# Kernel optimization log

Measured on AMD Instinct MI355X. Metric: run time of the kernel, lower is better.

## Reference

```python
import jax, jax.numpy as jnp
from jax import lax
import numpy as np

D_MODEL = 1024
BATCH = 16
SEQ = 256
DEPTH = 4
DEC_BATCH = 8
DEC_SEQ = 2048
PAST_LEN = 256

GRID_W = 64
N_EVEN = (DEPTH + 1) // 2
N_ODD = DEPTH // 2
D_FF = 4 * D_MODEL
EPS = 1e-6
ROPE_BASE = 10000.0
CHUNK = 64
Q_BLOCK = 128
H_A = 4
DK_A = 64
DV_A = 128
GATE_RANK = 16
GATE_NORM = 16.0
H_B = 4
DK_B = 64
DV_B = 128
H_C = 8
Q_LORA = 256
KV_LORA = 256
QK_NOPE = 128
QK_ROPE = 64
V_HEAD_C = 128
A_QK = H_A * DK_A
A_V = H_A * DV_A
B_QK = H_B * DK_B
B_V = H_B * DV_B
EVEN_SPLITS = (A_QK, A_QK, A_V, A_V, 2 * GATE_RANK, B_QK, B_QK, B_V, B_V)
EVEN_IN = 2 * A_QK + 2 * A_V + 2 * GATE_RANK + 2 * B_QK + 2 * B_V
EVEN_OUT = A_V + B_V
ODD_SPLITS = (Q_LORA, KV_LORA, QK_ROPE)
ODD_IN = Q_LORA + KV_LORA + QK_ROPE


def rms_norm(x, g=None):
    xf = x.astype(jnp.float32)
    y = xf * lax.rsqrt(jnp.mean(jnp.square(xf), axis=-1, keepdims=True) + EPS)
    if g is not None:
        y = y * g.astype(jnp.float32)
    return y.astype(x.dtype)


def split_cols(x, sizes):
    return jnp.split(x, np.cumsum(sizes)[:-1].tolist(), axis=-1)


def ada_mod(cond, w_ada, b_ada):
    m = jnp.einsum('bd,de->be', jax.nn.silu(cond), w_ada) + b_ada
    return jnp.split(m[:, None, :], 6, axis=-1)


def pre_norm_mod(x, g, shift, scale):
    return rms_norm(x, g) * (1.0 + scale) + shift


def post_norm_residual(x, y, g, gate):
    return x + gate * rms_norm(y, g)


def sq_relu_mlp(h, w1, w2):
    u = jax.nn.relu(jnp.einsum('bld,df->blf', h, w1))
    return jnp.einsum('blf,fd->bld', jnp.square(u), w2)


def axial_rope(rows, rot_dim):
    row = jnp.repeat(jnp.arange(rows), GRID_W).astype(jnp.float32)
    col = jnp.tile(jnp.arange(GRID_W), rows).astype(jnp.float32)
    n_freq = rot_dim // 4
    inv = ROPE_BASE ** (-jnp.arange(n_freq, dtype=jnp.float32) / n_freq)
    ang = jnp.concatenate([row[:, None] * inv, col[:, None] * inv], axis=-1)
    return jnp.cos(ang), jnp.sin(ang)


def apply_rope(x, cos, sin):
    half = x.shape[-1] // 2
    xf = x.astype(jnp.float32)
    x1, x2 = xf[..., :half], xf[..., half:]
    c, s = cos[None, :, None, :], sin[None, :, None, :]
    return jnp.concatenate([x1 * c - x2 * s, x1 * s + x2 * c], axis=-1).astype(x.dtype)


def chunked_gated_scan(q, k, v, log_a, s0):
    nb, L, H, _ = q.shape
    dv = v.shape[-1]
    n = L // CHUNK

    def to_chunks(t):
        t = t.astype(jnp.float32).reshape(nb, n, CHUNK, H, t.shape[-1])
        return jnp.transpose(t, (1, 0, 3, 2, 4))

    qc, kc, vc, gc = to_chunks(q), to_chunks(k), to_chunks(v), to_chunks(log_a)
    causal_in_chunk = jnp.tril(jnp.ones((CHUNK, CHUNK), dtype=bool))

    def step(S, inp):
        qi, ki, vi, gi = inp
        b = jnp.cumsum(gi, axis=2)
        b_last = b[:, :, -1:, :]
        q_dec = qi * jnp.exp(b)
        k_inv = ki * jnp.exp(-b)
        a = jnp.where(causal_in_chunk, jnp.einsum('bhik,bhjk->bhij', q_dec, k_inv), 0.0)
        o = jnp.einsum('bhik,bhkv->bhiv', q_dec, S) + jnp.einsum('bhij,bhjv->bhiv', a, vi)
        k_up = ki * jnp.exp(b_last - b)
        S_new = jnp.exp(b_last[:, :, 0, :])[..., None] * S + jnp.einsum('bhjk,bhjv->bhkv', k_up, vi)
        return S_new, o

    S_fin, oc = lax.scan(step, s0.astype(jnp.float32), (qc, kc, vc, gc))
    o = jnp.transpose(oc, (1, 0, 3, 2, 4)).reshape(nb, L, H, dv)
    return o.astype(q.dtype), S_fin


def bidir_scan(q, k, v, log_a_fwd, log_a_bwd, s_fwd, s_bwd):
    flip = lambda t: jnp.flip(t, axis=1)
    o_f, S_f = chunked_gated_scan(q, k, v, log_a_fwd, s_fwd)
    o_b, S_b = chunked_gated_scan(flip(q), flip(k), flip(v), flip(log_a_bwd), s_bwd)
    return o_f + flip(o_b), S_f, S_b


def even_mixer(h, w_in, w_gk2, b_gk2, gla_norm, ret_decay, w_out, s_gla, s_ret, rope):
    nb, L, _ = h.shape
    proj = jnp.einsum('bld,de->ble', h, w_in)
    qa, ka, va, ga, gk_lr, qb, kb, vb, gb = split_cols(proj, EVEN_SPLITS)
    qa = qa.reshape(nb, L, H_A, DK_A) * DK_A ** -0.5
    ka = ka.reshape(nb, L, H_A, DK_A)
    va = va.reshape(nb, L, H_A, DV_A)
    gate_pre = jnp.einsum('bldr,drk->bldk', gk_lr.reshape(nb, L, 2, GATE_RANK), w_gk2) + b_gk2
    log_a = (jax.nn.log_sigmoid(gate_pre.astype(jnp.float32)) / GATE_NORM).reshape(nb, L, 2, H_A, DK_A)
    o_a, sa_f, sa_b = bidir_scan(qa, ka, va, log_a[:, :, 0], log_a[:, :, 1], s_gla[:, 0], s_gla[:, 1])
    o_a = rms_norm(o_a, gla_norm).reshape(nb, L, A_V) * jax.nn.silu(ga)
    qb = qb.reshape(nb, L, H_B, DK_B)
    kb = kb.reshape(nb, L, H_B, DK_B) * DK_B ** -0.5
    vb = vb.reshape(nb, L, H_B, DV_B)
    if rope is not None:
        qb, kb = apply_rope(qb, *rope), apply_rope(kb, *rope)
    log_g = -jnp.exp(ret_decay.astype(jnp.float32))
    g_f = jnp.broadcast_to(log_g[0][:, None], (nb, L, H_B, DK_B))
    g_b = jnp.broadcast_to(log_g[1][:, None], (nb, L, H_B, DK_B))
    o_b, sb_f, sb_b = bidir_scan(qb, kb, vb, g_f, g_b, s_ret[:, 0], s_ret[:, 1])
    o_b = rms_norm(o_b).reshape(nb, L, B_V) * jax.nn.silu(gb)
    y = jnp.einsum('ble,ed->bld', jnp.concatenate([o_a, o_b], axis=-1), w_out)
    return y, jnp.stack([sa_f, sa_b], axis=1), jnp.stack([sb_f, sb_b], axis=1)


def blocked_attention(q, k, v):
    nb, Lq, H, dq = q.shape
    dv = v.shape[-1]
    scale = dq ** -0.5
    kf, vf = k.astype(jnp.float32), v.astype(jnp.float32)
    qblocks = jnp.moveaxis(q.reshape(nb, Lq // Q_BLOCK, Q_BLOCK, H, dq), 1, 0)

    def one_block(qi):
        s = jnp.einsum('bqhd,bkhd->bhqk', qi.astype(jnp.float32), kf) * scale
        p = jax.nn.softmax(s, axis=-1)
        return jnp.einsum('bhqk,bkhv->bqhv', p, vf).astype(q.dtype)

    out = lax.map(one_block, qblocks)
    return jnp.moveaxis(out, 0, 1).reshape(nb, Lq, H, dv)


def mla_expand(ckv, kpe, w_kv_b, rope):
    nb, L, _ = ckv.shape
    kv = jnp.einsum('blr,re->ble', ckv, w_kv_b).reshape(nb, L, H_C, QK_NOPE + V_HEAD_C)
    k_pe = kpe[:, :, None, :]
    if rope is not None:
        k_pe = apply_rope(k_pe, *rope)
    k = jnp.concatenate([kv[..., :QK_NOPE], jnp.broadcast_to(k_pe, (nb, L, H_C, QK_ROPE))], axis=-1)
    return k, kv[..., QK_NOPE:]


def mla_mixer(h, w_in, q_a_norm, w_q_b, kv_a_norm, w_kv_b, w_out, rope, ckv_ctx=None, kpe_ctx=None):
    nb, L, _ = h.shape
    q_lat, ckv, kpe = split_cols(jnp.einsum('bld,de->ble', h, w_in), ODD_SPLITS)
    q = jnp.einsum('blr,re->ble', rms_norm(q_lat, q_a_norm), w_q_b).reshape(nb, L, H_C, QK_NOPE + QK_ROPE)
    ckv = rms_norm(ckv, kv_a_norm)
    k, v = mla_expand(ckv, kpe, w_kv_b, rope)
    if rope is not None:
        q = jnp.concatenate([q[..., :QK_NOPE], apply_rope(q[..., QK_NOPE:], *rope)], axis=-1)
    if ckv_ctx is not None:
        k_c, v_c = mla_expand(ckv_ctx, kpe_ctx, w_kv_b, None)
        k = jnp.concatenate([k_c, k], axis=1)
        v = jnp.concatenate([v_c, v], axis=1)
    o = blocked_attention(q, k, v)
    y = jnp.einsum('ble,ed->bld', o.reshape(nb, L, H_C * V_HEAD_C), w_out)
    return y, ckv, kpe


def setup_inputs(seed: int = 0) -> dict:
    key = jax.random.key(seed)
    ks = iter(jax.random.split(key, 32))
    nrm = lambda shape, scale: jax.random.normal(next(ks), shape, jnp.float32) * scale
    gain = lambda shape: 1.0 + nrm(shape, 0.05)
    decay_init = jnp.log(-jnp.log1p(-(2.0 ** (-5.0 - jnp.arange(H_B, dtype=jnp.float32)))))
    return {
        'x_prompt': nrm((BATCH, SEQ, D_MODEL), 1.0),
        'x_sample': nrm((DEC_BATCH, DEC_SEQ, D_MODEL), 1.0),
        'cache_ckv': nrm((DEC_BATCH, N_ODD, PAST_LEN, KV_LORA), 1.0),
        'cache_kpe': nrm((DEC_BATCH, N_ODD, PAST_LEN, QK_ROPE), 1.0),
        'state_gla': nrm((DEC_BATCH, N_EVEN, 2, H_A, DK_A, DV_A), 1.0),
        'state_ret': nrm((DEC_BATCH, N_EVEN, 2, H_B, DK_B, DV_B), 1.0),
        'c': nrm((DEC_BATCH, D_MODEL), 1.0),
        'c_ctx': nrm((D_MODEL,), 1.0),
        'w_ada': nrm((DEPTH, D_MODEL, 6 * D_MODEL), 0.5 * D_MODEL ** -0.5),
        'b_ada': nrm((DEPTH, 6 * D_MODEL), 0.02),
        'norm_mix_pre': gain((DEPTH, D_MODEL)),
        'norm_mix_post': gain((DEPTH, D_MODEL)),
        'norm_mlp_pre': gain((DEPTH, D_MODEL)),
        'norm_mlp_post': gain((DEPTH, D_MODEL)),
        'w_in_even': nrm((N_EVEN, D_MODEL, EVEN_IN), D_MODEL ** -0.5),
        'w_gk2': nrm((N_EVEN, 2, GATE_RANK, A_QK), GATE_RANK ** -0.5),
        'b_gk2': nrm((N_EVEN, 2, A_QK), 0.1),
        'gla_norm': gain((N_EVEN, DV_A)),
        'ret_decay': decay_init + nrm((N_EVEN, 2, H_B), 0.05),
        'w_out_even': nrm((N_EVEN, EVEN_OUT, D_MODEL), EVEN_OUT ** -0.5),
        'w_in_odd': nrm((N_ODD, D_MODEL, ODD_IN), D_MODEL ** -0.5),
        'q_a_norm': gain((N_ODD, Q_LORA)),
        'w_q_b': nrm((N_ODD, Q_LORA, H_C * (QK_NOPE + QK_ROPE)), Q_LORA ** -0.5),
        'kv_a_norm': gain((N_ODD, KV_LORA)),
        'w_kv_b': nrm((N_ODD, KV_LORA, H_C * (QK_NOPE + V_HEAD_C)), KV_LORA ** -0.5),
        'w_out_odd': nrm((N_ODD, H_C * V_HEAD_C, D_MODEL), (H_C * V_HEAD_C) ** -0.5),
        'w_mlp1': nrm((DEPTH, D_MODEL, D_FF), D_MODEL ** -0.5),
        'w_mlp2': nrm((DEPTH, D_FF, D_MODEL), D_FF ** -0.5),
    }


def reference(x_prompt, x_sample, cache_ckv, cache_kpe, state_gla, state_ret, c, c_ctx,
              w_ada, b_ada, norm_mix_pre, norm_mix_post, norm_mlp_pre, norm_mlp_post,
              w_in_even, w_gk2, b_gk2, gla_norm, ret_decay, w_out_even,
              w_in_odd, q_a_norm, w_q_b, kv_a_norm, w_kv_b, w_out_odd,
              w_mlp1, w_mlp2):
    n_lat = x_sample.shape[1]
    rows = n_lat // GRID_W
    rope_ret = axial_rope(rows, DK_B)
    rope_mla = axial_rope(rows, QK_ROPE)
    nb_ctx = x_prompt.shape[0]
    zero_gla = jnp.zeros((nb_ctx, 2, H_A, DK_A, DV_A), jnp.float32)
    zero_ret = jnp.zeros((nb_ctx, 2, H_B, DK_B, DV_B), jnp.float32)

    xc, xl = x_prompt, x_sample
    new_ckv, new_kpe, new_gla, new_ret = [], [], [], []
    for l in range(DEPTH):
        i = l // 2
        sh1c, sc1c, gt1c, sh2c, sc2c, gt2c = ada_mod(c_ctx[None, :], w_ada[l], b_ada[l])
        sh1l, sc1l, gt1l, sh2l, sc2l, gt2l = ada_mod(c, w_ada[l], b_ada[l])
        hc = pre_norm_mod(xc, norm_mix_pre[l], sh1c, sc1c)
        hl = pre_norm_mod(xl, norm_mix_pre[l], sh1l, sc1l)
# ... rest of the reference not shown
```

## Files before the change

kernel.hip:

```cpp
#include <hip/hip_runtime.h>
#include <hip/hip_bf16.h>
#include <cstdio>
#include <cstdint>
namespace pg8 {
#define PG8_LAS __attribute__((address_space(3)))
typedef unsigned short bf16_t;
typedef short bf16x8 __attribute__((ext_vector_type(8)));
typedef float f32x4 __attribute__((ext_vector_type(4)));
typedef unsigned u32x4 __attribute__((ext_vector_type(4)));
constexpr int BM = 256, BK = 64, HALF = 128, HTB = HALF * BK * 2  , STAGE_BYTES = 8 * HTB, NXCD = 8, WGM = 8;

__host__ __device__ __forceinline__ int lds_byte(int r, int c) { const int st = (r >> 4) * 2 + (c >> 5), rr = r & 15, cc = c & 31, ob = rr * 64 + cc * 2; return st * 1024 + (ob ^ (((ob >> 9) & 1) << 5)); }
__host__ __device__ __forceinline__ void stage_rc(int b, int& R, int& C) { const int st = b / 1024, sb = b % 1024, swz = sb ^ (((sb >> 9) & 1) << 5); R = (st >> 1) * 16 + swz / 64; C = (st & 1) * 32 + (swz % 64) / 2; }
__host__ __device__ __forceinline__ int perm32(int rho) { const int n = rho >> 4, i = rho & 15; return 8 * (i >> 2) + 4 * n + (i & 3); }

struct Unit { int pm, pn, ks, kt0, nt; };
struct Gemm { const bf16_t* A; const bf16_t* Bt; int M, N, K; };

struct StaticOrder {
    int nM, nN, nwg, G, c, ntk;
    __host__ __device__ void init(int M, int N, int G_, int c_, int K) { nM = M / BM; nN = N / BM; nwg = nM * nN; G = G_; c = c_; ntk = K / BK; }
    __host__ __device__ bool next(int i, Unit& u) const {
        const long L = (long)i * G + c; if (L >= nwg) return false;
        int wgid = (int)L; { const int q = nwg / NXCD, r = nwg % NXCD, xcd = wgid % NXCD, off = wgid / NXCD; wgid = (xcd < r ? xcd * (q + 1) : r * (q + 1) + (xcd - r) * q) + off; }
        const int nig = WGM * nN, gid = wgid / nig, fm = gid * WGM, gsz = (nM - fm) < WGM ? (nM - fm) : WGM;
        u.pm = fm + ((wgid % nig) % gsz); u.pn = (wgid % nig) / gsz; u.ks = -1; u.kt0 = 0; u.nt = ntk; return true;
    }
    __device__ __forceinline__ void a_ready(const Unit&) const {}
    __device__ __forceinline__ void done(const Unit&) const {}
};


struct TailSplitOrder {
    int c, ntk, mode;
    __device__ void init(int c_, int K, int mode_) { c = c_; ntk = K / BK; mode = mode_; }
    __device__ __forceinline__ bool next(int i, Unit& u) const {
        const int xcd = c & 7, j = c >> 3;
        const int round = i + (mode == 2 ? 1 : 0); const bool tail = round != 0;
        u.pm = tail ? 64 + xcd * 2 + (j & 1) : xcd * 8 + (j & 7);
        u.pn = tail ? (j >> 1) & 3 : j >> 3;
        u.ks = tail ? j >> 3 : -1;
        u.nt = tail ? ntk >> 2 : ntk;
        u.kt0 = tail ? (j >> 3) * (ntk >> 2) : 0;
        return round == 0 ? mode != 2 : (round == 1 && mode != 1);
    }
    __device__ __forceinline__ void a_ready(const Unit&) const {}
    __device__ __forceinline__ void done(const Unit&) const {}
};

typedef float f32x2c_t __attribute__((ext_vector_type(2))); typedef __bf16 bf16x2c_t __attribute__((ext_vector_type(2)));
__device__ __forceinline__ unsigned cvt_pk_bf16(float lo, float hi) { f32x2c_t v = {lo, hi}; bf16x2c_t b = __builtin_convertvector(v, bf16x2c_t); return __builtin_bit_cast(unsigned, b); }

template <int ACT> struct EpiBf16 {
    static constexpr bool PERM = true, AFTER_DRAIN = false;
    bf16_t* O; int ldc;
    __device__ __forceinline__ void operator()(const f32x4 (&acc)[2][2][4][2], const Unit& u, int wr, int wc, int fr, int fq) const {
        const int row0 = u.pm * BM + wr * 64 + fr; const int col0 = u.pn * BM + wc * 32 + 8 * fq;
#pragma unroll
        for (int ai = 0; ai < 2; ++ai)
#pragma unroll
            for (int m = 0; m < 4; ++m) { bf16_t* rowp = O + (size_t)(row0 + ai * HALF + m * 16) * ldc + col0;
#pragma unroll
                for (int bj = 0; bj < 2; ++bj) { f32x4 v0 = acc[ai][bj][m][0], v1 = acc[ai][bj][m][1];
                    if (ACT == 1) {
#pragma unroll
                        for (int j = 0; j < 4; ++j) { const float a = fmaxf(v0[j], 0.f), b = fmaxf(v1[j], 0.f); v0[j] = a * a; v1[j] = b * b; } }
                    u32x4 w; w.x = cvt_pk_bf16(v0[0], v0[1]); w.y = cvt_pk_bf16(v0[2], v0[3]); w.z = cvt_pk_bf16(v1[0], v1[1]); w.w = cvt_pk_bf16(v1[2], v1[3]);
                    *(u32x4*)(rowp + bj * HALF) = w; } }
    }
};
struct EpiYsplit {
    static constexpr bool PERM = true, AFTER_DRAIN = false;
    bf16_t* Y; bf16_t* SL;
    __device__ __forceinline__ void operator()(const f32x4 (&acc)[2][2][4][2], const Unit& u, int wr, int wc, int fr, int fq) const {
        const int row0 = u.pm * BM + wr * 64 + fr; const int col0 = u.pn * BM + wc * 32 + 8 * fq;
        if (u.ks < 0) {
#pragma unroll
            for (int ai = 0; ai < 2; ++ai)
#pragma unroll
                for (int m = 0; m < 4; ++m) { bf16_t* rowp = Y + (size_t)(row0 + ai * HALF + m * 16) * 1024 + col0;
#pragma unroll
                    for (int bj = 0; bj < 2; ++bj) { const f32x4 v0 = acc[ai][bj][m][0], v1 = acc[ai][bj][m][1];
                        u32x4 w; w.x = cvt_pk_bf16(v0[0], v0[1]); w.y = cvt_pk_bf16(v0[2], v0[3]); w.z = cvt_pk_bf16(v1[0], v1[1]); w.w = cvt_pk_bf16(v1[2], v1[3]);
                        *(u32x4*)(rowp + bj * HALF) = w; } }
        } else {
            bf16_t* base = SL + (size_t)u.ks * (4096 * 1024);
#pragma unroll
            for (int ai = 0; ai < 2; ++ai)
#pragma unroll
                for (int m = 0; m < 4; ++m) { bf16_t* rowp = base + (size_t)(row0 - 16384 + ai * HALF + m * 16) * 1024 + col0;
#pragma unroll
                    for (int bj = 0; bj < 2; ++bj) { const f32x4 v0 = acc[ai][bj][m][0], v1 = acc[ai][bj][m][1];
                        u32x4 w; w.x = cvt_pk_bf16(v0[0], v0[1]); w.y = cvt_pk_bf16(v0[2], v0[3]); w.z = cvt_pk_bf16(v1[0], v1[1]); w.w = cvt_pk_bf16(v1[2], v1[3]);
                        *(u32x4*)(rowp + bj * HALF) = w; } }
        }
    }
};
struct EpiOddIn {
    static constexpr bool PERM = false, AFTER_DRAIN = true;
    bf16_t* QN; bf16_t* ACKV; float* KPERAW; float* out_ckv; float* out_kpe; const float* gq; const float* gkv; int li;
    __device__ __forceinline__ void fused(f32x4 (&acc)[2][2][4][2], const Unit& u, int wr, int wc, int fr, int fq, PG8_LAS unsigned char* lds, int wid, int lane) const {
        PG8_LAS float* P = (PG8_LAS float*)lds;
        if (u.pn < 2) {
#pragma unroll
            for (int ai = 0; ai < 2; ++ai)
#pragma unroll
                for (int m = 0; m < 4; ++m) { float s = 0.f;
#pragma unroll
                    for (int bj = 0; bj < 2; ++bj)
#pragma unroll
                        for (int n = 0; n < 2; ++n) { const f32x4 x = acc[ai][bj][m][n]; s += (x[0] * x[0] + x[1] * x[1]) + (x[2] * x[2] + x[3] * x[3]); }
                    s += __shfl_xor(s, 16); s += __shfl_xor(s, 32);
                    if (fq == 0) P[(ai * HALF + wr * 64 + m * 16 + fr) * 4 + wc] = s; }
        }
        asm volatile("s_waitcnt lgkmcnt(0)" ::: "memory"); __builtin_amdgcn_s_barrier(); asm volatile("" ::: "memory");
        if (u.pn < 2) {
            const float* gv = u.pn == 0 ? gq : gkv;
#pragma unroll
            for (int ai = 0; ai < 2; ++ai)
#pragma unroll
                for (int m = 0; m < 4; ++m) { const int r = ai * HALF + wr * 64 + m * 16 + fr; const int grow = u.pm * BM + r;
                    const float tot = (P[r * 4 + 0] + P[r * 4 + 1]) + (P[r * 4 + 2] + P[r * 4 + 3]);
                    const float rstd = 1.0f / sqrtf(tot * (1.0f / 256.0f) + 1e-6f);
                    const int drow = grow < 4096 ? grow : 4096 + ((grow - 4096) >> 11) * 2304 + 256 + ((grow - 4096) & 2047);
#pragma unroll
                    for (int bj = 0; bj < 2; ++bj)
#pragma unroll
                        for (int n = 0; n < 2; ++n) { const int col = bj * HALF + wc * 32 + n * 16 + 4 * fq; const f32x4 g = *(const f32x4*)(gv + col);
                            const f32x4 v = acc[ai][bj][m][n] * rstd * g;
                            unsigned long long w = (unsigned long long)cvt_pk_bf16(v[0], v[1]) | ((unsigned long long)cvt_pk_bf16(v[2], v[3]) << 32);
                            if (u.pn == 0) *(unsigned long long*)(QN + (size_t)grow * 256 + col) = w;
                            else { *(unsigned long long*)(ACKV + (size_t)drow * 256 + col) = w;
                                   if (grow < 4096) *(f32x4*)(out_ckv + ((size_t)((grow >> 8) * 2 + li) * 256 + (grow & 255)) * 256 + col) = v; } } }
        } else if (wc < 2) {
#pragma unroll
            for (int ai = 0; ai < 2; ++ai)
#pragma unroll
                for (int m = 0; m < 4; ++m) { const int r = ai * HALF + wr * 64 + m * 16 + fr; const int grow = u.pm * BM + r;
#pragma unroll
                    for (int n = 0; n < 2; ++n) { const int col = wc * 32 + n * 16 + 4 * fq; const f32x4 v = acc[ai][0][m][n];
                        *(f32x4*)(KPERAW + (size_t)grow * 64 + col) = v;
                        if (grow < 4096) *(f32x4*)(out_kpe + ((size_t)((grow >> 8) * 2 + li) * 256 + (grow & 255)) * 64 + col) = v; } }
        }
    }
};

template <class Epi, class Sched, bool ALIGN_EPI = false, bool SP2 = false>
__device__ __forceinline__ void gemm_phase(PG8_LAS unsigned char* lds, const Gemm g, const Sched& S, const Epi& E, const int tid) {
    const int  wid = __builtin_amdgcn_readfirstlane(tid >> 6), lane = tid & 63, wr = wid >> 2, wc = wid & 3, fr = lane & 15, fq = lane >> 4;
    const int K = g.K;
    unsigned voffA[2], voffB[2];
// ... 419 lines not shown
    xcd_barrier(bar);
    RowVec R; int ncur = -1;
#pragma unroll
    for (int j = 0; j < 4; ++j) { R.gp[j] = *(const f32x4*)(g_post + l4 + 256 * j); R.gt[j] = R.gp[j]; }
#pragma unroll
    for (int i = 0; i < 10; ++i) { const int row = gw * 10 + i;
        if (row < M) {
            const int n = row < M_CTX ? 8 : ((row - M_CTX) >> 11);
            if (n != ncur) { ncur = n;
#pragma unroll
                for (int j = 0; j < 4; ++j) R.gt[j] = *(const f32x4*)(gate + (size_t)n * 6144 + l4 + 256 * j); }
            f32x4 v[4], yv[4];
#pragma unroll
            for (int j = 0; j < 4; ++j) v[j] = (f32x4){bflo(xw[i][j].x), bfhi(xw[i][j].x), bflo(xw[i][j].y), bfhi(xw[i][j].y)};
            row_y(yv, Y, SL, row, l4); row_post(v, yv, R);
#pragma unroll
            for (int j = 0; j < 4; ++j) *(f32x4*)(OUT + (size_t)row * D + l4 + 256 * j) = v[j];
        } }
}

__device__ __forceinline__ int crow(int r, int hi) { return (r & 3) + 8 * (r >> 2) + 4 * hi; }
__device__ __forceinline__ unsigned cvtpk(float lo, float hi) { return pk2(lo, hi); }
#define SBAR() __builtin_amdgcn_sched_barrier(0)
__device__ __forceinline__ int vst_row(int k, int NB) { const int kk = (k & ~0xC) | ((k & 4) << 1) | ((k & 8) >> 1); return (kk >> 3) * NB * 512 + (kk & 7) * 64; }
__device__ __forceinline__ int vst(int k, int c, int NB) { return vst_row(k, NB) + (c >> 5) * 512 + (c & 31) * 2; }
__device__ __forceinline__ int v_rd_base(int lane) { return ((lane & 3) << 3) | (((lane >> 2) & 3) << 6) | (((lane >> 4) & 1) << 5) | (((lane >> 5) & 1) << 8); }
template <int OFF> __device__ __forceinline__ s16x4 tr_read(unsigned vb) { s16x4 r; asm volatile("ds_read_b64_tr_b16 %0, %1 offset:%2" : "=&v"(r) : "v"(vb), "i"(OFF) : "memory"); return r; }
#define PKF(L, H) ((bf16x8){L[0], L[1], L[2], L[3], H[0], H[1], H[2], H[3]})
#define PK4(P, BASE, OUT) do { unsigned a0_ = cvtpk(P[BASE + 0], P[BASE + 1]), a1_ = cvtpk(P[BASE + 2], P[BASE + 3]);   \
    unsigned b0_ = cvtpk(P[BASE + 4], P[BASE + 5]), b1_ = cvtpk(P[BASE + 6], P[BASE + 7]);                              \
    auto r0_ = __builtin_amdgcn_permlane32_swap(a0_, b0_, false, false); auto r1_ = __builtin_amdgcn_permlane32_swap(a1_, b1_, false, false); \
    v4u w_ = {r0_[0], r1_[0], r0_[1], r1_[1]}; OUT = __builtin_bit_cast(bf16x8, w_); } while (0)
__device__ __forceinline__ float fexp(float x) { return __builtin_amdgcn_exp2f(x * 1.4426950408889634f); }
__device__ __forceinline__ float logsig(float x) { return fminf(x, 0.f) - 0.6931471805599453f * __builtin_amdgcn_logf(1.0f + __builtin_amdgcn_exp2f(-1.4426950408889634f * fabsf(x))); }

constexpr int SC_T = 0  , SC_TSZ = 32768, SC_QD = 0, SC_KI = 8192, SC_VT = 16384, SC_ST = 65536, SC_BT = 81920  , SC_TOT = 114688, SC_DL = 115200  ;
__device__ __forceinline__ void scan_phase(Frame& F, const Params& P, int li) {
    unsigned char* ws = PWS;
    const bf16* PROJ = (const bf16*)(ws + WS_BIG);
    const float* ROPE = (const float*)(ws + WS_ROPE);
    LAS unsigned char* G = F.lds;
    const unsigned gaddr = (unsigned)(uintptr_t)G;
    const bool isP = F.wave >= 4; const int gw4 = F.wave & 3;
    const int ri = gw4 >> 1, dh = gw4 & 1;
#define SC_BAR() do { asm volatile("s_waitcnt lgkmcnt(0)" ::: "memory"); __builtin_amdgcn_s_barrier(); asm volatile("" ::: "memory"); } while (0)
#define SC_TOK(c, i) (dir == 0 ? 64 * (c) + (i) : L - 1 - (64 * (c) + (i)))
    for (int u0 = F.bid; u0 < 256; u0 += F.G) for (int kk_ = 0; kk_ < (u0 < 128 ? 1 : 2); ++kk_) {
        __syncthreads();
        const bool lat = u0 < 128; const int u = lat ? u0 : 2 * (u0 - 128) + kk_;
        const int sb = u >> 4, hh = (u >> 1) & 7, dir = u & 1;
        const int L = lat ? L_LAT : L_CTX, row0 = lat ? M_CTX + sb * L_LAT : sb * L_CTX, NC = L / 64;
        const bool gla = hh < 4; const int h = hh & 3;
        const int qc = (gla ? PC_QA : PC_QB) + h * 64, kc = (gla ? PC_KA : PC_KB) + h * 64, vc = (gla ? PC_VA : PC_VB) + h * 128, gkc = PC_GK + dir * 16;
        bf16* OUT = (bf16*)(ws + (dir == 0 ? WS_Y : WS_HB));
        const float* rdec_p = PIN(I_RDEC); const float* wgk2_p = PIN(I_WGK2); const float* bgk2_p = PIN(I_BGK2);
        const float lgr = gla ? 0.f : -fexp(rdec_p[(li * 2 + dir) * 4 + h]);
        f32x16 sacc[2]; sacc[0] = f32x16{}; sacc[1] = f32x16{}; v4u w2f = {0u, 0u, 0u, 0u}; float gbias = 0.f;
        { int t0_ = F.tid; asm volatile("" : "+v"(t0_)); const int lane = t0_ & 63, r32 = lane & 31, hi = lane >> 5;
          if (isP) {
              if (gla) { const int kcol = h * 64 + 32 * (gw4 & 1) + r32; const float* wp_ = wgk2_p + ((size_t)(li * 2 + dir) * 16 + 8 * hi) * 256 + kcol;
                  w2f = (v4u){pk2(wp_[0], wp_[256]), pk2(wp_[512], wp_[768]), pk2(wp_[1024], wp_[1280]), pk2(wp_[1536], wp_[1792])};
                  gbias = bgk2_p[(li * 2 + dir) * 256 + kcol]; }
              else if (t0_ < 256 + 192) ((LAS float*)(G + SC_DL))[t0_ - 256] = fexp(64.0f * lgr);
          } else {
              const float* S0 = (gla ? PIN(I_SGLA) : PIN(I_SRET)) + ((size_t)((sb * 2 + li) * 2 + dir) * 4 + h) * 8192;
              if (lat) {
#pragma unroll
                  for (int d = 0; d < 2; ++d)
#pragma unroll
                      for (int r = 0; r < 16; ++r) sacc[d][r] = S0[(32 * ri + crow(r, hi)) * 128 + 32 * (2 * dh + d) + r32];
              }
#pragma unroll
              for (int d = 0; d < 2; ++d)
#pragma unroll
                  for (int r = 0; r < 16; r += 2) { const unsigned w = pk2(sacc[d][r], sacc[d][r + 1]);
                      LAS unsigned char* sp_ = G + SC_ST + (hi + 4 * ri) * 2048 + (2 * dh + d) * 512 + r32 * 2 + ((r >> 3) & 1) * 4096 + ((r & 3) + 4 * ((r >> 2) & 1)) * 64;
                      *(LAS unsigned short*)sp_ = (unsigned short)w; *(LAS unsigned short*)(sp_ + 64) = (unsigned short)(w >> 16); }
          } }
        v4u pq0 = {}, pq1 = {}, pk0 = {}, pk1 = {}, pv[4] = {}; v4u pga = {0u, 0u, 0u, 0u}; float cs[16] = {}; float tsum = 0.f;
#define SC_LOADRAW(c) do { const unsigned ro_ = (unsigned)(row0 + SC_TOK(c, sti)) * (unsigned)(EVEN_NP * 2); const char* pc_ = (const char*)PROJ; \
        pq0 = *(const v4u*)(pc_ + (ro_ + (unsigned)(qc + 8 * c8) * 2u)); pq1 = *(const v4u*)(pc_ + (ro_ + (unsigned)(qc + 32 + 8 * c8) * 2u)); \
        pk0 = *(const v4u*)(pc_ + (ro_ + (unsigned)(kc + 8 * c8) * 2u)); pk1 = *(const v4u*)(pc_ + (ro_ + (unsigned)(kc + 32 + 8 * c8) * 2u)); \
        _Pragma("unroll") for (int m_ = 0; m_ < 4; ++m_) pv[m_] = *(const v4u*)(pc_ + (ro_ + (unsigned)(vc + c8 * 32 + 8 * m_) * 2u)); } while (0)
#define SC_LOADGK(c) do { pga = *(const v4u*)((const char*)PROJ + ((unsigned)(row0 + SC_TOK(c, 32 * (gw4 >> 1) + r32)) * (unsigned)(EVEN_NP * 2) + (unsigned)(gkc + 8 * hi) * 2u)); } while (0)
        if (isP && gla) { int t0_ = F.tid; asm volatile("" : "+v"(t0_)); const int r32 = t0_ & 31, hi = (t0_ >> 5) & 1; SC_LOADGK(0); }
        for (int s = -3; s < NC; ++s) {
            int tid_o = F.tid; asm volatile("" : "+v"(tid_o));
            const int lane = tid_o & 63, r32 = lane & 31, hi = lane >> 5, tgp = tid_o & 255, sti = tgp >> 2, c8 = tgp & 3;
            if (isP) {
                if (gla && s + 2 >= 0 && s + 2 < NC) {
                    const int th = gw4 >> 1, kq = 32 * (gw4 & 1) + r32; LAS float* BTw = (LAS float*)(G + SC_BT + ((s + 2) & 1) * 16384);
                    const float t0v = ((LAS float*)(G + SC_TOT))[kq]; const float pre = th ? t0v : 0.f;
#pragma unroll
                    for (int r = 0; r < 16; ++r) BTw[(32 * th + crow(r, hi)) * 64 + kq] = pre + cs[r];
                    if (th == 1 && hi == 0) ((LAS float*)(G + SC_DL))[((s + 2) % 3) * 64 + kq] = fexp(pre + tsum);
                }
                if (s + 1 >= 0 && s + 1 < NC) {
                    LAS unsigned char* T = G + SC_T + ((s + 1) & 1) * SC_TSZ;
                    float q[16], kk[16];
#define UNPK(dst, o, W_) do { const v4u w_ = (W_); dst[o + 0] = bflo(w_[0]); dst[o + 1] = bfhi(w_[0]); dst[o + 2] = bflo(w_[1]); dst[o + 3] = bfhi(w_[1]); dst[o + 4] = bflo(w_[2]); dst[o + 5] = bfhi(w_[2]); dst[o + 6] = bflo(w_[3]); dst[o + 7] = bfhi(w_[3]); } while (0)
                    UNPK(q, 0, pq0); UNPK(q, 8, pq1); UNPK(kk, 0, pk0); UNPK(kk, 8, pk1);
                    if (gla) {
                        const LAS float* BTr = (const LAS float*)(G + SC_BT + ((s + 1) & 1) * 16384) + sti * 64 + 8 * c8;
                        const f32x4 x0 = *(const LAS f32x4*)BTr, x1 = *(const LAS f32x4*)(BTr + 4), x2 = *(const LAS f32x4*)(BTr + 32), x3 = *(const LAS f32x4*)(BTr + 36);
#pragma unroll
                        for (int e = 0; e < 4; ++e) { const float e0 = fexp(x0[e]), e1 = fexp(x1[e]), e2 = fexp(x2[e]), e3 = fexp(x3[e]);
                            q[e] *= 0.125f * e0; kk[e] *= __builtin_amdgcn_rcpf(e0); q[4 + e] *= 0.125f * e1; kk[4 + e] *= __builtin_amdgcn_rcpf(e1);
                            q[8 + e] *= 0.125f * e2; kk[8 + e] *= __builtin_amdgcn_rcpf(e2); q[12 + e] *= 0.125f * e3; kk[12 + e] *= __builtin_amdgcn_rcpf(e3); }
                    } else {
                        if (lat) {
                            const float* cp = ROPE + (size_t)SC_TOK(s + 1, sti) * 32 + 8 * c8; const f32x4 c0 = *(const f32x4*)cp, c1 = *(const f32x4*)(cp + 4), s0 = *(const f32x4*)(cp + 65536), s1 = *(const f32x4*)(cp + 65540);
#pragma unroll
                            for (int e = 0; e < 8; ++e) { const float c = e < 4 ? c0[e & 3] : c1[e & 3], sn = e < 4 ? s0[e & 3] : s1[e & 3];
                                const float q1 = q[e], q2 = q[8 + e]; q[e] = q1 * c - q2 * sn; q[8 + e] = q1 * sn + q2 * c;
                                const float k1 = kk[e], k2 = kk[8 + e]; kk[e] = k1 * c - k2 * sn; kk[8 + e] = k1 * sn + k2 * c; }
                        }
                        const float bb = (float)(sti + 1) * lgr, eb = fexp(bb), ek = 0.125f * __builtin_amdgcn_rcpf(eb);
#pragma unroll
                        for (int e = 0; e < 16; ++e) { q[e] *= eb; kk[e] *= ek; }
                    }
                    *(LAS v4u*)(T + SC_QD + vst(sti, 8 * c8, 2)) = (v4u){pk2(q[0], q[1]), pk2(q[2], q[3]), pk2(q[4], q[5]), pk2(q[6], q[7])};
                    *(LAS v4u*)(T + SC_QD + vst(sti, 32 + 8 * c8, 2)) = (v4u){pk2(q[8], q[9]), pk2(q[10], q[11]), pk2(q[12], q[13]), pk2(q[14], q[15])};
                    *(LAS v4u*)(T + SC_KI + vst(sti, 8 * c8, 2)) = (v4u){pk2(kk[0], kk[1]), pk2(kk[2], kk[3]), pk2(kk[4], kk[5]), pk2(kk[6], kk[7])};
                    *(LAS v4u*)(T + SC_KI + vst(sti, 32 + 8 * c8, 2)) = (v4u){pk2(kk[8], kk[9]), pk2(kk[10], kk[11]), pk2(kk[12], kk[13]), pk2(kk[14], kk[15])};
#pragma unroll
                    for (int m = 0; m < 4; ++m) *(LAS v4u*)(T + SC_VT + vst(sti, c8 * 32 + 8 * m, 4)) = pv[m];
                }
                if (s + 2 >= 0 && s + 2 < NC) SC_LOADRAW(s + 2);
            } else if (s >= 0) {
                LAS unsigned char* T = G + SC_T + (s & 1) * SC_TSZ; const unsigned taddr = gaddr + SC_T + (s & 1) * SC_TSZ;
                bf16x8 qf[4]; bf16x8 pa0, pa1, pa2, pa3;
                { const int qb_ = vst_row(32 * ri + r32, 2) + 16 * hi;
                  qf[0] = *(const LAS bf16x8*)(T + SC_QD + qb_); qf[1] = *(const LAS bf16x8*)(T + SC_QD + qb_ + 32); qf[2] = *(const LAS bf16x8*)(T + SC_QD + qb_ + 512); qf[3] = *(const LAS bf16x8*)(T + SC_QD + qb_ + 544); }
                { f32x16 p0 = {}, p1 = {};
                  const int kb0 = vst_row(r32, 2) + 16 * hi, kb1 = vst_row(32 + r32, 2) + 16 * hi;
                  { const bf16x8 a0 = *(const LAS bf16x8*)(T + SC_KI + kb0), a1 = *(const LAS bf16x8*)(T + SC_KI + kb0 + 32), a2 = *(const LAS bf16x8*)(T + SC_KI + kb0 + 512), a3 = *(const LAS bf16x8*)(T + SC_KI + kb0 + 544);
                    p0 = __builtin_amdgcn_mfma_f32_32x32x16_bf16(a0, qf[0], p0, 0, 0, 0); p0 = __builtin_amdgcn_mfma_f32_32x32x16_bf16(a1, qf[1], p0, 0, 0, 0);
                    p0 = __builtin_amdgcn_mfma_f32_32x32x16_bf16(a2, qf[2], p0, 0, 0, 0); p0 = __builtin_amdgcn_mfma_f32_32x32x16_bf16(a3, qf[3], p0, 0, 0, 0); }
                  if (ri == 1) {
                      const bf16x8 c0 = *(const LAS bf16x8*)(T + SC_KI + kb1), c1 = *(const LAS bf16x8*)(T + SC_KI + kb1 + 32), c2 = *(const LAS bf16x8*)(T + SC_KI + kb1 + 512), c3 = *(const LAS bf16x8*)(T + SC_KI + kb1 + 544);
                      p1 = __builtin_amdgcn_mfma_f32_32x32x16_bf16(c0, qf[0], p1, 0, 0, 0); p1 = __builtin_amdgcn_mfma_f32_32x32x16_bf16(c1, qf[1], p1, 0, 0, 0);
                      p1 = __builtin_amdgcn_mfma_f32_32x32x16_bf16(c2, qf[2], p1, 0, 0, 0); p1 = __builtin_amdgcn_mfma_f32_32x32x16_bf16(c3, qf[3], p1, 0, 0, 0); }
#pragma unroll
                  for (int r = 0; r < 16; ++r) { const bool keep = crow(r, hi) <= r32; if (ri == 0) { p0[r] = keep ? p0[r] : 0.f; } else { p1[r] = keep ? p1[r] : 0.f; } }
                  PK4(p0, 0, pa0); PK4(p0, 8, pa1); PK4(p1, 0, pa2); PK4(p1, 8, pa3); }
                const unsigned vb = taddr + SC_VT + v_rd_base(lane) + dh * 1024, sbv = gaddr + SC_ST + v_rd_base(lane) + dh * 1024;
#define SC_FR4(dst, base, d) do { const s16x4 l0_ = tr_read<(d) * 512>(base), h0_ = tr_read<(d) * 512 + 2048>(base), l1_ = tr_read<(d) * 512 + 4096>(base), h1_ = tr_read<(d) * 512 + 4096 + 2048>(base); \
                  const s16x4 l2_ = tr_read<(d) * 512 + 8192>(base), h2_ = tr_read<(d) * 512 + 8192 + 2048>(base), l3_ = tr_read<(d) * 512 + 12288>(base), h3_ = tr_read<(d) * 512 + 12288 + 2048>(base); \
                  asm volatile("s_waitcnt lgkmcnt(0)" ::: "memory"); SBAR(); \
                  dst[0] = PKF(l0_, h0_); dst[1] = PKF(l1_, h1_); dst[2] = PKF(l2_, h2_); dst[3] = PKF(l3_, h3_); } while (0)
#define SC_OBLK(d) do { bf16x8 vf_[4], sf_[4]; SC_FR4(vf_, vb, d); SC_FR4(sf_, sbv, d); f32x16 o_ = {}; \
                  o_ = __builtin_amdgcn_mfma_f32_32x32x16_bf16(pa0, vf_[0], o_, 0, 0, 0); o_ = __builtin_amdgcn_mfma_f32_32x32x16_bf16(pa1, vf_[1], o_, 0, 0, 0); \
                  if (ri == 1) { o_ = __builtin_amdgcn_mfma_f32_32x32x16_bf16(pa2, vf_[2], o_, 0, 0, 0); o_ = __builtin_amdgcn_mfma_f32_32x32x16_bf16(pa3, vf_[3], o_, 0, 0, 0); } \
                  o_ = __builtin_amdgcn_mfma_f32_32x32x16_bf16(qf[0], sf_[0], o_, 0, 0, 0); o_ = __builtin_amdgcn_mfma_f32_32x32x16_bf16(qf[1], sf_[1], o_, 0, 0, 0); \
                  o_ = __builtin_amdgcn_mfma_f32_32x32x16_bf16(qf[2], sf_[2], o_, 0, 0, 0); o_ = __builtin_amdgcn_mfma_f32_32x32x16_bf16(qf[3], sf_[3], o_, 0, 0, 0); \
                  char* dst_ = (char*)OUT; \
                  _Pragma("unroll") for (int r = 0; r < 16; r += 2) { const int i_ = 32 * ri + crow(r, hi); const int t_ = SC_TOK(s, i_); const unsigned w_ = pk2(o_[r], o_[r + 1]); \
                      const unsigned a_ = (unsigned)(row0 + t_) * (unsigned)(D * 2) + (unsigned)(hh * 128 + 64 * dh + 32 * (d) + r32) * 2u; \
                      *(bf16*)(dst_ + a_) = (bf16)w_; *(bf16*)(dst_ + (dir == 0 ? a_ + (unsigned)(D * 2) : a_ - (unsigned)(D * 2))) = (bf16)(w_ >> 16); } SBAR(); } while (0)
                SC_OBLK(0); SC_OBLK(1);
            }
            SC_BAR();
            if (isP) {
                if (gla && s + 3 < NC) {
                    const int th = gw4 >> 1, kq = 32 * (gw4 & 1) + r32;
                    f32x16 gp;
#pragma unroll
// ... 234 lines not shown
        AT_RESC(ALC); if (MODE == 2) AT_WAITBAR(5); else if (MODE == 1) AT_WAITBAR(2); else AT_WAITBAR(0); s = AT_S1; } while (0)
    AT_DMA_K(2, 2); AT_DMA_V(1, 1);
    { AT_KADDR(); at_qkt(pA0, pA1, lds + AT_KN, lds + AT_KP, qr, kbs, pbs); } at_partialSM(pA0, pA1, m_reg, mnA, alA);
    AT_WAITBAR(5); s = 1;
    int t = 1;
    for (; t + 4 < NT; t += 2) {
        AT_STEP(pB0, pB1, mnB, alB, pA0, pA1, alA, t, 2);
        AT_STEP(pA0, pA1, mnA, alA, pB0, pB1, alB, t + 1, 2);
    }
    AT_STEP(pB0, pB1, mnB, alB, pA0, pA1, alA, NT - 3, 2);
    AT_STEP(pA0, pA1, mnA, alA, pB0, pB1, alB, NT - 2, 1);
    AT_STEP(pB0, pB1, mnB, alB, pA0, pA1, alA, NT - 1, 0);
    at_finishSM(pB0, pB1, alB, l_reg, pa0, pa1, pa2, pa3); SBAR();
    at_pv(o, vb0 + AT_S2 * AT_VB, pa0, pa1, pa2, pa3);
    if (hi == 0) li_l[r32] = l_reg; asm volatile("s_waitcnt lgkmcnt(0)" ::: "memory");
    float rli[16];
#pragma unroll
    for (int r = 0; r < 16; ++r) rli[r] = __builtin_amdgcn_rcpf(li_l[crow(r, hi)]);
    bf16* Ow = Orow0 + (size_t)(wid * 32) * D;
#pragma unroll
    for (int r = 0; r < 16; r += 2) { const int orow = crow(r, hi);
#pragma unroll
        for (int d0 = 0; d0 < 4; ++d0) { const unsigned w = pk2(o[d0][r] * rli[r], o[d0][r + 1] * rli[r + 1]);
            Ow[(size_t)orow * D + d0 * 32 + r32] = (bf16)w; Ow[(size_t)(orow + 1) * D + d0 * 32 + r32] = (bf16)(w >> 16); } }
#undef AT_GLDS
#undef AT_OPQ
#undef AT_KADDR
#undef AT_DMA_K
#undef AT_DMA_V
#undef AT_RESC
#undef AT_WAITBAR
#undef AT_S1
#undef AT_S2
#undef AT_STEP
}
__device__ __forceinline__ void attn_phase(Frame& F, const Params& P, int li) {
    unsigned char* ws = PWS;
    const bf16* Q = (const bf16*)(ws + WS_Q); const bf16* KV = (const bf16*)(ws + WS_KV); const bf16* KPE = (const bf16*)(ws + WS_KPE);
    bf16* OB = (bf16*)(ws + WS_HB); const float* ROPE = (const float*)(ws + WS_ROPE);
    for (int u = F.vcu; u < 256 + 128; u += F.G) {
        for (int k = 0; k < 2; ++k) {
            int qrow0, kvrow0, nkeys, h, tpos0;
            if (u < 256) { const int id = 2 * u + k, lb = id >> 6, qb = id & 7; h = (id >> 3) & 7; qrow0 = M_CTX + lb * L_LAT + qb * 256; kvrow0 = M_CTX + lb * LKV; nkeys = LKV; tpos0 = qb * 256; }
            else { if (k == 1) break; const int id = u - 256, b = id >> 3; h = id & 7; qrow0 = b * L_CTX; kvrow0 = b * L_CTX; nkeys = L_CTX; tpos0 = -1; }
            __syncthreads();
            attn_unit(F, Q + (size_t)qrow0 * 1536 + h * 192, KV + (size_t)kvrow0 * 2048 + h * 256, KPE + (size_t)kvrow0 * 64, OB + (size_t)qrow0 * D + h * 128, nkeys, ROPE, tpos0);
        }
    }
}

constexpr int N_PHASES = 2 + 2 * 16;
__global__ void __launch_bounds__(NWAVES * 64, 2) hyb_fwd(Params P) {
    extern __shared__ __attribute__((aligned(16))) unsigned char lds_raw[];
    Frame F;
    F.lds = (LAS unsigned char*)lds_raw;
    F.tid = threadIdx.x; F.lane = F.tid & 63; F.wave = __builtin_amdgcn_readfirstlane(F.tid >> 6);
    F.G = gridDim.x; { const int bx = blockIdx.x; F.vcu = (F.G % 8 == 0) ? (bx % 8) * (F.G / 8) + bx / 8 : bx; }
    volatile LAS unsigned* MISC = (volatile LAS unsigned*)(F.lds + LDS_MISC);
    if (F.tid < 64) MISC[F.tid] = 0u;
    if (F.tid < 30) { const unsigned long long v = F.tid < 28 ? (unsigned long long)P.in[F.tid] : (F.tid == 28 ? (unsigned long long)P.out : (unsigned long long)P.ws);
        volatile LAS unsigned* pt = (volatile LAS unsigned*)(F.lds + LDS_PT) + 2 * F.tid; pt[0] = (unsigned)v; pt[1] = (unsigned)(v >> 32); }
    __syncthreads();
    const int use_bar = P.use_bar, ph_hi = P.ph_hi;
    XcdBarrier bar; bar.bar = (unsigned*)(PWS + WS_CTL) + 4096; bar.x = 0; bar.st = nullptr;
    if (use_bar) bar = xcd_barrier_post((unsigned*)(PWS + WS_CTL) + 4096, MISC + 8);

    for (int ph = P.ph_lo; ph < ph_hi; ++ph) {
#define REFRESH_ID() do { int t_ = threadIdx.x; asm volatile("" : "+v"(t_)); F.tid = t_; F.lane = t_ & 63; F.wave = __builtin_amdgcn_readfirstlane(t_ >> 6); \
          int g_ = gridDim.x, b_ = blockIdx.x; asm volatile("" : "+s"(g_), "+s"(b_)); F.G = g_; F.vcu = (g_ % 8 == 0) ? (b_ % 8) * (g_ / 8) + b_ / 8 : b_; F.bid = b_; } while (0)
        REFRESH_ID();
        unsigned char* ws = PWS;
        bf16* XBF = (bf16*)(POUT + OUT_Y);
        bf16* HB = (bf16*)(ws + WS_HB); bf16* YB = (bf16*)(ws + WS_Y); const bf16* SL = (const bf16*)(ws + WS_SLAB);
        const float* MOD = (const float*)(ws + WS_MOD);
        if (ph == 0) { p0_prologue(F, P); }
        else if (ph == 1) {
            const float* m0 = MOD;
            row_pass(F, PIN(I_XP), PIN(I_XS), true, nullptr, nullptr, nullptr, nullptr, nullptr, PIN(I_NMIXPRE), m0 + 1024, m0, HB, false, true);
        } else {
            const int q = ph - 2, pair = q / 16, r = q % 16; const bool odd = r >= 8; const int l = 2 * pair + (odd ? 1 : 0), k = odd ? r - 8 : r;
            const float* ml = MOD + (size_t)l * 9 * 6144;
            const int kind = k < 3 ? (odd ? 10 + k : (k == 2 ? 8 : k)) : (k == 3 ? 2 : k == 4 ? 3 : k == 5 ? 4 : k == 6 ? 5 : 6);
            if (kind == 0) {
                pg8::Gemm g{HB, (const bf16*)(ws + WS_WINE) + (size_t)pair * EVEN_NP * 1024, M, EVEN_NP, 1024}; pg8::StaticOrder S; S.init(M, EVEN_NP, F.G, F.bid, 1024);
                pg8::EpiBf16<0> E{(bf16*)(ws + WS_BIG), EVEN_NP};
                pg8::gemm_phase<pg8::EpiBf16<0>, pg8::StaticOrder, true, true>(F.lds, g, S, E, F.tid);
            } else if (kind == 1) {
                scan_phase(F, P, pair);
            } else if (kind == 8) {
                scan_combine(F, P, pair);
            } else if (kind == 2) {
                const bf16* W = odd ? (const bf16*)(ws + WS_WOUTO) + (size_t)pair * 1024 * 1024 : (const bf16*)(ws + WS_WOUTE) + (size_t)pair * 1024 * 1024;
                pg8::Gemm g{HB, W, M, 1024, 1024}; pg8::TailSplitOrder S; S.init(F.bid, 1024, 0);
                pg8::EpiYsplit E{YB, (bf16*)(ws + WS_SLAB)};
                pg8::gemm_phase<pg8::EpiYsplit, pg8::TailSplitOrder, true, true>(F.lds, g, S, E, F.tid);
            } else if (kind == 3) {
                row_pass(F, PIN(I_XP), PIN(I_XS), l == 0, XBF, YB, SL, PIN(I_NMIXPOST) + l * 1024, ml + 2048, PIN(I_NMLPPRE) + l * 1024, ml + 4096, ml + 3072, HB, true, true);
            } else if (kind == 4) {
                pg8::Gemm g{HB, (const bf16*)(ws + WS_W1) + (size_t)l * 4096 * 1024, M, FF, 1024}; pg8::StaticOrder S; S.init(M, FF, F.G, F.bid, 1024);
                pg8::EpiBf16<1> E{(bf16*)(ws + WS_BIG), FF};
                pg8::gemm_phase<pg8::EpiBf16<1>, pg8::StaticOrder, true, true>(F.lds, g, S, E, F.tid);
            } else if (kind == 5) {
                pg8::Gemm g{(const bf16*)(ws + WS_BIG), (const bf16*)(ws + WS_W2) + (size_t)l * 1024 * 4096, M, 1024, FF}; pg8::TailSplitOrder S; S.init(F.bid, FF, 0);
                pg8::EpiYsplit E{YB, (bf16*)(ws + WS_SLAB)};
                pg8::gemm_phase<pg8::EpiYsplit, pg8::TailSplitOrder, true, true>(F.lds, g, S, E, F.tid);
            } else if (kind == 6) {
                const float* mn = ml + 9 * 6144;
                if (l < 3) row_pass(F, nullptr, nullptr, false, XBF, YB, SL, PIN(I_NMLPPOST) + l * 1024, ml + 5120, PIN(I_NMIXPRE) + (l + 1) * 1024, mn + 1024, mn, HB, true, true);
                else { bar.bar = (unsigned*)(PWS + WS_CTL) + 4096; row_pass_final(F, bar, XBF, POUT + OUT_Y, YB, SL, PIN(I_NMLPPOST) + l * 1024, ml + 5120); }
            } else if (kind == 10) {
                pg8::Gemm g{HB, (const bf16*)(ws + WS_WINO) + (size_t)pair * ODD_NP * 1024, M, ODD_NP, 1024}; pg8::StaticOrder S; S.init(M, ODD_NP, F.G, F.bid, 1024);
                pg8::EpiOddIn E{(bf16*)(ws + WS_QN), (bf16*)(ws + WS_ACKV), (float*)(ws + WS_Y), POUT + OUT_CKV, POUT + OUT_KPE,
                                PIN(I_QAN) + pair * 256, PIN(I_KVAN) + pair * 256, pair};
                pg8::gemm_phase<pg8::EpiOddIn, pg8::StaticOrder, false, true>(F.lds, g, S, E, F.tid);
                REFRESH_ID(); cache_pass(F, P, pair);
            } else if (kind == 11) {
                kpe_pass(F, P, pair); REFRESH_ID();
                { pg8::Gemm g{(const bf16*)(ws + WS_QN), (const bf16*)(ws + WS_WQB) + (size_t)pair * 1536 * 256, M, 1536, 256}; pg8::StaticOrder S; S.init(M, 1536, F.G, F.bid, 256);
                  pg8::EpiBf16<0> E{(bf16*)(ws + WS_Q), 1536};
                  pg8::gemm_phase<pg8::EpiBf16<0>, pg8::StaticOrder, true, true>(F.lds, g, S, E, F.tid); }
                REFRESH_ID();
                { pg8::Gemm g{(const bf16*)(ws + WS_ACKV), (const bf16*)(ws + WS_WKVB) + (size_t)pair * 2048 * 256, MKV, 2048, 256}; pg8::StaticOrder S; S.init(MKV, 2048, F.G, F.bid, 256);
                  pg8::EpiBf16<0> E{(bf16*)(ws + WS_KV), 2048};
                  pg8::gemm_phase<pg8::EpiBf16<0>, pg8::StaticOrder, true, true>(F.lds, g, S, E, F.tid); }
            } else if (kind == 12) {
                attn_phase(F, P, pair);
            }
        }
        if (ph + 1 < ph_hi) { if (use_bar) { bar.bar = (unsigned*)(PWS + WS_CTL) + 4096; xcd_barrier(bar); } else { VM_WAIT(); __syncthreads(); } }
    }
}

extern "C" void kernel_launch(void* const* d_in, const int* in_sizes, int n_in, void* d_out, int out_size, void* d_ws, size_t ws_size, hipStream_t stream) {
    static int grid = 0;
    if (grid == 0) {
        if (n_in != 28 || out_size != 27787264 || ws_size < WS_END) { fprintf(stderr, "kernel_launch: unexpected shapes: n_in %d out %d ws %zu (need >= %zu)\n", n_in, out_size, ws_size, (size_t)WS_END); grid = -1; return; }
        int dev = 0, cus = 0, per_cu = 0;
        if (hipGetDevice(&dev) != hipSuccess || hipDeviceGetAttribute(&cus, hipDeviceAttributeMultiprocessorCount, dev) != hipSuccess) { grid = -1; return; }
        if (hipFuncSetAttribute((const void*)hyb_fwd, hipFuncAttributeMaxDynamicSharedMemorySize, LDS_BYTES) != hipSuccess) { fprintf(stderr, "kernel_launch: hipFuncSetAttribute failed\n"); grid = -1; return; }
        if (hipOccupancyMaxActiveBlocksPerMultiprocessor(&per_cu, (const void*)hyb_fwd, NWAVES * 64, LDS_BYTES) != hipSuccess || per_cu < 1) { fprintf(stderr, "kernel_launch: occupancy query reports %d\n", per_cu); }
        (void)hipGetLastError();
        grid = cus;
    }
    if (grid < 0) return;
    (void)hipMemsetAsync((char*)d_ws + WS_CTL, 0, CTL_ZERO_BYTES, stream);
    Params a{};
    for (int i = 0; i < 28; ++i) a.in[i] = (const float*)d_in[i];
    a.out = (float*)d_out; a.ws = (unsigned char*)d_ws;
    a.ph_lo = 0; a.ph_hi = N_PHASES; a.use_bar = 1; a.pad = 0;
    hipLaunchKernelGGL(hyb_fwd, dim3(grid), dim3(NWAVES * 64), LDS_BYTES, stream, a);
    const hipError_t le = hipPeekAtLastError();
    if (le != hipSuccess) fprintf(stderr, "kernel_launch: launch failed: %s\n", hipGetErrorName(le));
}
```

Baseline: 3.069 ms.

## Custom work order for even input projection with split-K gate-key tail tiles

Replaces the static tile order of the even-layer input projection GEMM with a custom schedule. Full tiles cover the main 3072 columns, the narrow gate-rank column block is computed as full-K tiles for the context rows and as four-way split-K partial tiles for the latent rows. A new epilogue writes only the useful 32 gate columns into per-split slots. The scan then sums the four partials when loading gate keys. The aim is to stop computing a full 256-wide tile for only 32 useful columns and to balance the tail wave. The cost is extra loads and adds in the scan's gate-key path.

```diff
diff --git a/kernel.hip b/kernel.hip
--- a/kernel.hip
+++ b/kernel.hip
@@ -20,8 +20,9 @@
 struct StaticOrder {
     int nM, nN, nwg, G, c, ntk;
     __host__ __device__ void init(int M, int N, int G_, int c_, int K) { nM = M / BM; nN = N / BM; nwg = nM * nN; G = G_; c = c_; ntk = K / BK; }
-    __host__ __device__ bool next(int i, Unit& u) const {
-        const long L = (long)i * G + c; if (L >= nwg) return false;
+    __host__ __device__ bool next(int i, Unit& u) const { return map((long)i * G + c, u); }
+    __host__ __device__ bool map(long L, Unit& u) const {
+        if (L >= nwg) return false;
         int wgid = (int)L; { const int q = nwg / NXCD, r = nwg % NXCD, xcd = wgid % NXCD, off = wgid / NXCD; wgid = (xcd < r ? xcd * (q + 1) : r * (q + 1) + (xcd - r) * q) + off; }
         const int nig = WGM * nN, gid = wgid / nig, fm = gid * WGM, gsz = (nM - fm) < WGM ? (nM - fm) : WGM;
         u.pm = fm + ((wgid % nig) % gsz); u.pn = (wgid % nig) / gsz; u.ks = -1; u.kt0 = 0; u.nt = ntk; return true;
@@ -48,6 +49,25 @@
     __device__ __forceinline__ void done(const Unit&) const {}
 };
 
+struct EvenInOrder {
+    StaticOrder S12; int G, c;
+    __device__ void init(int G_, int c_) { S12.init(20480, 3072, G_, c_, 1024); G = G_; c = c_; }
+    __device__ __forceinline__ bool next(int i, Unit& u) const {
+        const int L = i * G + c;
+        Unit a; a.pm = 0; a.pn = 0; a.ks = -1; a.kt0 = 0; a.nt = 16; (void)S12.map(L < 960 ? L : 0, a);
+        const int q = L - 1024;
+        const bool full = L < 960, gkw = L >= 960 && L < 1024;
+        u.pm = full ? a.pm : (gkw ? L - 960 : 64 + (q >> 2));
+        u.pn = full ? a.pn : 12;
+        u.ks = (full || gkw) ? -1 : (q & 3);
+        u.nt = (full || gkw) ? 16 : 4;
+        u.kt0 = (full || gkw) ? 0 : 4 * (q & 3);
+        return L < 1088;
+    }
+    __device__ __forceinline__ void a_ready(const Unit&) const {}
+    __device__ __forceinline__ void done(const Unit&) const {}
+};
+
 typedef float f32x2c_t __attribute__((ext_vector_type(2))); typedef __bf16 bf16x2c_t __attribute__((ext_vector_type(2)));
 __device__ __forceinline__ unsigned cvt_pk_bf16(float lo, float hi) { f32x2c_t v = {lo, hi}; bf16x2c_t b = __builtin_convertvector(v, bf16x2c_t); return __builtin_bit_cast(unsigned, b); }
 
@@ -67,6 +87,32 @@
                         for (int j = 0; j < 4; ++j) { const float a = fmaxf(v0[j], 0.f), b = fmaxf(v1[j], 0.f); v0[j] = a * a; v1[j] = b * b; } }
                     u32x4 w; w.x = cvt_pk_bf16(v0[0], v0[1]); w.y = cvt_pk_bf16(v0[2], v0[3]); w.z = cvt_pk_bf16(v1[0], v1[1]); w.w = cvt_pk_bf16(v1[2], v1[3]);
                     *(u32x4*)(rowp + bj * HALF) = w; } }
+    }
+};
+struct EpiProj {
+    static constexpr bool PERM = true, AFTER_DRAIN = false;
+    bf16_t* O; int ldc;
+    __device__ __forceinline__ void operator()(const f32x4 (&acc)[2][2][4][2], const Unit& u, int wr, int wc, int fr, int fq) const {
+        const int row0 = u.pm * BM + wr * 64 + fr;
+        if (u.pn < 12) {
+            const int col0 = u.pn * BM + wc * 32 + 8 * fq;
+#pragma unroll
+            for (int ai = 0; ai < 2; ++ai)
+#pragma unroll
+                for (int m = 0; m < 4; ++m) { bf16_t* rowp = O + (size_t)(row0 + ai * HALF + m * 16) * ldc + col0;
+#pragma unroll
+                    for (int bj = 0; bj < 2; ++bj) { const f32x4 v0 = acc[ai][bj][m][0], v1 = acc[ai][bj][m][1];
+                        u32x4 w; w.x = cvt_pk_bf16(v0[0], v0[1]); w.y = cvt_pk_bf16(v0[2], v0[3]); w.z = cvt_pk_bf16(v1[0], v1[1]); w.w = cvt_pk_bf16(v1[2], v1[3]);
+                        *(u32x4*)(rowp + bj * HALF) = w; } }
+        } else if (wc == 0) {
+            const int col0 = 3072 + 32 * (u.ks < 0 ? 0 : u.ks) + 8 * fq;
+#pragma unroll
+            for (int ai = 0; ai < 2; ++ai)
+#pragma unroll
+                for (int m = 0; m < 4; ++m) { const f32x4 v0 = acc[ai][0][m][0], v1 = acc[ai][0][m][1];
+                    u32x4 w; w.x = cvt_pk_bf16(v0[0], v0[1]); w.y = cvt_pk_bf16(v0[2], v0[3]); w.z = cvt_pk_bf16(v1[0], v1[1]); w.w = cvt_pk_bf16(v1[2], v1[3]);
+                    *(u32x4*)(O + (size_t)(row0 + ai * HALF + m * 16) * ldc + col0) = w; }
+        }
     }
 };
 struct EpiYsplit {
@@ -652,7 +698,10 @@
         pq0 = *(const v4u*)(pc_ + (ro_ + (unsigned)(qc + 8 * c8) * 2u)); pq1 = *(const v4u*)(pc_ + (ro_ + (unsigned)(qc + 32 + 8 * c8) * 2u)); \
         pk0 = *(const v4u*)(pc_ + (ro_ + (unsigned)(kc + 8 * c8) * 2u)); pk1 = *(const v4u*)(pc_ + (ro_ + (unsigned)(kc + 32 + 8 * c8) * 2u)); \
         _Pragma("unroll") for (int m_ = 0; m_ < 4; ++m_) pv[m_] = *(const v4u*)(pc_ + (ro_ + (unsigned)(vc + c8 * 32 + 8 * m_) * 2u)); } while (0)
-#define SC_LOADGK(c) do { pga = *(const v4u*)((const char*)PROJ + ((unsigned)(row0 + SC_TOK(c, 32 * (gw4 >> 1) + r32)) * (unsigned)(EVEN_NP * 2) + (unsigned)(gkc + 8 * hi) * 2u)); } while (0)
+#define SC_LOADGK(c) do { const char* gp_ = (const char*)PROJ + ((unsigned)(row0 + SC_TOK(c, 32 * (gw4 >> 1) + r32)) * (unsigned)(EVEN_NP * 2) + (unsigned)(gkc + 8 * hi) * 2u); \
+        pga = *(const v4u*)gp_; \
+        if (row0 >= 16384) { const v4u p1_ = *(const v4u*)(gp_ + 64), p2_ = *(const v4u*)(gp_ + 128), p3_ = *(const v4u*)(gp_ + 192); \
+            _Pragma("unroll") for (int e_ = 0; e_ < 4; ++e_) pga[e_] = pk2((bflo(pga[e_]) + bflo(p1_[e_])) + (bflo(p2_[e_]) + bflo(p3_[e_])), (bfhi(pga[e_]) + bfhi(p1_[e_])) + (bfhi(p2_[e_]) + bfhi(p3_[e_]))); } } while (0)
         if (isP && gla) { int t0_ = F.tid; asm volatile("" : "+v"(t0_)); const int r32 = t0_ & 31, hi = (t0_ >> 5) & 1; SC_LOADGK(0); }
         for (int s = -3; s < NC; ++s) {
             int tid_o = F.tid; asm volatile("" : "+v"(tid_o));
@@ -1053,9 +1102,9 @@
             const float* ml = MOD + (size_t)l * 9 * 6144;
             const int kind = k < 3 ? (odd ? 10 + k : (k == 2 ? 8 : k)) : (k == 3 ? 2 : k == 4 ? 3 : k == 5 ? 4 : k == 6 ? 5 : 6);
             if (kind == 0) {
-                pg8::Gemm g{HB, (const bf16*)(ws + WS_WINE) + (size_t)pair * EVEN_NP * 1024, M, EVEN_NP, 1024}; pg8::StaticOrder S; S.init(M, EVEN_NP, F.G, F.bid, 1024);
-                pg8::EpiBf16<0> E{(bf16*)(ws + WS_BIG), EVEN_NP};
-                pg8::gemm_phase<pg8::EpiBf16<0>, pg8::StaticOrder, true, true>(F.lds, g, S, E, F.tid);
+                pg8::Gemm g{HB, (const bf16*)(ws + WS_WINE) + (size_t)pair * EVEN_NP * 1024, M, EVEN_NP, 1024}; pg8::EvenInOrder S; S.init(F.G, F.bid);
+                pg8::EpiProj E{(bf16*)(ws + WS_BIG), EVEN_NP};
+                pg8::gemm_phase<pg8::EpiProj, pg8::EvenInOrder, true, true>(F.lds, g, S, E, F.tid);
             } else if (kind == 1) {
                 scan_phase(F, P, pair);
             } else if (kind == 8) {
```

New measurement: 3.063 ms. Within noise of the previous version (-0.2%).
